# Performance work log

Measured on AMD Instinct MI355X. Metric: run time of the kernel, lower is better.

The kernel has to match this reference:

```python
"""Hybrid decoder trunk: 4 interleaved layers alternating stick-breaking attention (even layers)
and sliding-window GQA with attention sinks (odd layers). Each layer is wrapped in a macaron pair of
half-step SwiGLU FFNs, and every sub-layer is pre-RMSNorm.

Inputs:  x (BATCH, SEQ, D_MODEL) float32, positions (BATCH, SEQ) int32, plus per-layer weights.
Output:  (BATCH, SEQ, D_MODEL).
"""
import jax, jax.numpy as jnp
from jax import lax
import numpy as np

D_MODEL = 1024
BATCH = 8
SEQ = 4096
DEPTH = 4

HEAD_DIM = 64
SB_HEADS = D_MODEL // HEAD_DIM
SW_Q_HEADS = D_MODEL // HEAD_DIM
SW_KV_HEADS = max(1, SW_Q_HEADS // 8)
SW_GROUP = SW_Q_HEADS // SW_KV_HEADS
SW_IN = (SW_Q_HEADS + 2 * SW_KV_HEADS) * HEAD_DIM
WINDOW = 128
BLOCK = 128
ROPE_THETA = 500000.0
ROT_DIM = HEAD_DIM // 4
D_FF = ((8 * D_MODEL // 3 + 255) // 256) * 256
N_MIXERS = 2
N_SB_LAYERS = (DEPTH + 1) // 2
N_SW_LAYERS = DEPTH // 2
EPS = 1e-6


def rms_norm(x, gain):
    xf = x.astype(jnp.float32)
    y = xf * lax.rsqrt(jnp.mean(xf * xf, axis=-1, keepdims=True) + EPS)
    return (y * gain.astype(jnp.float32)).astype(x.dtype)


def swiglu(h, w_gate_up, w_down):
    gate, up = jnp.split(h @ w_gate_up, 2, axis=-1)
    return (jax.nn.silu(gate) * up) @ w_down


def rope_angles(positions):
    inv_freq = ROPE_THETA ** (-jnp.arange(0, ROT_DIM, 2, dtype=jnp.float32) / ROT_DIM)
    ang = positions.astype(jnp.float32)[..., None] * inv_freq
    return jnp.cos(ang), jnp.sin(ang)


def apply_partial_rope(x, cos, sin):
    half = ROT_DIM // 2
    x1 = x[..., :half].astype(jnp.float32)
    x2 = x[..., half:ROT_DIM].astype(jnp.float32)
    rot = jnp.concatenate([x1 * cos - x2 * sin, x2 * cos + x1 * sin], axis=-1).astype(x.dtype)
    return jnp.concatenate([rot, x[..., ROT_DIM:]], axis=-1)


def stick_breaking_attention(h, w_in, w_out):
    b, s, _ = h.shape
    q, k, v = jnp.split(h @ w_in, 3, axis=-1)
    q = q.reshape(b, s, SB_HEADS, HEAD_DIM).transpose(0, 2, 1, 3)
    k = k.reshape(b, s, SB_HEADS, HEAD_DIM).transpose(0, 2, 1, 3)
    v = v.reshape(b, s, SB_HEADS, HEAD_DIM).transpose(0, 2, 1, 3)
    scale = HEAD_DIM ** -0.5
    outs = []
    for blk in range(s // BLOCK):
        t0 = blk * BLOCK
        kv_len = t0 + BLOCK
        qb = q[:, :, t0:kv_len]
        kb = k[:, :, :kv_len]
        vb = v[:, :, :kv_len]
        z = jnp.einsum('bhtd,bhsd->bhts', qb, kb).astype(jnp.float32) * scale
        causal = (np.arange(kv_len)[None, :] < (t0 + np.arange(BLOCK))[:, None])
        log_beta = jax.nn.log_sigmoid(z)
        log_keep = jnp.where(causal, log_beta - z, 0.0)
        later = lax.cumsum(log_keep, axis=3, reverse=True) - log_keep
        weights = jnp.where(causal, jnp.exp(log_beta + later), 0.0)
        outs.append(jnp.einsum('bhts,bhsd->bhtd', weights.astype(vb.dtype), vb))
    o = jnp.concatenate(outs, axis=2).transpose(0, 2, 1, 3).reshape(b, s, SB_HEADS * HEAD_DIM)
    return o @ w_out


def sliding_window_attention(h, positions, w_in, w_out, q_gain, k_gain, sinks):
    b, s, _ = h.shape
    nb = s // BLOCK
    qkv = h @ w_in
    nq = SW_Q_HEADS * HEAD_DIM
    nk = SW_KV_HEADS * HEAD_DIM
    q = qkv[..., :nq].reshape(b, s, SW_KV_HEADS, SW_GROUP, HEAD_DIM)
    k = qkv[..., nq:nq + nk].reshape(b, s, SW_KV_HEADS, HEAD_DIM)
    v = qkv[..., nq + nk:].reshape(b, s, SW_KV_HEADS, HEAD_DIM)
    q = rms_norm(q, q_gain)
    k = rms_norm(k, k_gain)
    cos, sin = rope_angles(positions)
    q = apply_partial_rope(q, cos[:, :, None, None, :], sin[:, :, None, None, :])
    k = apply_partial_rope(k, cos[:, :, None, :], sin[:, :, None, :])
    pad = jnp.zeros((b, BLOCK, SW_KV_HEADS, HEAD_DIM), k.dtype)
    k_pad = jnp.concatenate([pad, k], axis=1).reshape(b, nb + 1, BLOCK, SW_KV_HEADS, HEAD_DIM)
    v_pad = jnp.concatenate([pad, v], axis=1).reshape(b, nb + 1, BLOCK, SW_KV_HEADS, HEAD_DIM)
    k_band = jnp.concatenate([k_pad[:, :-1], k_pad[:, 1:]], axis=2)
    v_band = jnp.concatenate([v_pad[:, :-1], v_pad[:, 1:]], axis=2)
    qb = q.reshape(b, nb, BLOCK, SW_KV_HEADS, SW_GROUP, HEAD_DIM)
    scores = jnp.einsum('bntkgd,bnskd->bnkgts', qb, k_band).astype(jnp.float32) * (HEAD_DIM ** -0.5)
    blk_start = np.arange(nb)[:, None, None] * BLOCK
    q_pos = blk_start + np.arange(BLOCK)[None, :, None]
    k_pos = blk_start - BLOCK + np.arange(2 * BLOCK)[None, None, :]
    mask = (k_pos >= 0) & (k_pos <= q_pos) & (q_pos - k_pos < WINDOW)
    scores = jnp.where(mask[None, :, None, None], scores, -jnp.inf)
    sink = sinks.astype(jnp.float32).reshape(SW_KV_HEADS, SW_GROUP)[None, None, :, :, None, None]
    m = jnp.maximum(jnp.max(scores, axis=-1, keepdims=True), sink)
    p = jnp.exp(scores - m)
    probs = p / (jnp.sum(p, axis=-1, keepdims=True) + jnp.exp(sink - m))
    o = jnp.einsum('bnkgts,bnskd->bntkgd', probs.astype(v_band.dtype), v_band)
    return o.reshape(b, s, SW_Q_HEADS * HEAD_DIM) @ w_out


def setup_inputs(seed: int = 0) -> dict:
    key = jax.random.key(seed)
    ks = jax.random.split(key, 14)
    f32 = jnp.float32
    x = jax.random.normal(ks[0], (BATCH, SEQ, D_MODEL), f32)
    offsets = jax.random.randint(ks[1], (BATCH, 1), 0, 1024, dtype=jnp.int32)
    positions = offsets + jnp.arange(SEQ, dtype=jnp.int32)[None, :]
    norm_gains = 1.0 + 0.02 * jax.random.normal(ks[2], (DEPTH, 3, D_MODEL), f32)
    ffn_w_gate_up = jax.random.normal(ks[3], (DEPTH, 2, D_MODEL, 2 * D_FF), f32) * D_MODEL ** -0.5
    ffn_w_down = jax.random.normal(ks[4], (DEPTH, 2, D_FF, D_MODEL), f32) * D_FF ** -0.5
    sb_w_in = jax.random.normal(ks[5], (N_SB_LAYERS, D_MODEL, 3 * SB_HEADS * HEAD_DIM), f32) * D_MODEL ** -0.5
    sb_w_out = jax.random.normal(ks[6], (N_SB_LAYERS, SB_HEADS * HEAD_DIM, D_MODEL), f32) * (SB_HEADS * HEAD_DIM) ** -0.5
    sw_w_in = jax.random.normal(ks[7], (N_SW_LAYERS, D_MODEL, SW_IN), f32) * D_MODEL ** -0.5
    sw_w_out = jax.random.normal(ks[8], (N_SW_LAYERS, SW_Q_HEADS * HEAD_DIM, D_MODEL), f32) * (SW_Q_HEADS * HEAD_DIM) ** -0.5
    sw_q_gain = 1.0 + 0.02 * jax.random.normal(ks[9], (N_SW_LAYERS, HEAD_DIM), f32)
    sw_k_gain = 1.0 + 0.02 * jax.random.normal(ks[10], (N_SW_LAYERS, HEAD_DIM), f32)
    sw_sinks = 0.5 * jax.random.normal(ks[11], (N_SW_LAYERS, SW_Q_HEADS), f32)
    return {'x': x, 'positions': positions, 'norm_gains': norm_gains,
            'ffn_w_gate_up': ffn_w_gate_up, 'ffn_w_down': ffn_w_down,
            'sb_w_in': sb_w_in, 'sb_w_out': sb_w_out,
            'sw_w_in': sw_w_in, 'sw_w_out': sw_w_out,
            'sw_q_gain': sw_q_gain, 'sw_k_gain': sw_k_gain, 'sw_sinks': sw_sinks}


def reference(x, positions, norm_gains, ffn_w_gate_up, ffn_w_down, sb_w_in, sb_w_out,
              sw_w_in, sw_w_out, sw_q_gain, sw_k_gain, sw_sinks):
    for i in range(DEPTH):
        slot = i // N_MIXERS
        x = x + 0.5 * swiglu(rms_norm(x, norm_gains[i, 0]), ffn_w_gate_up[i, 0], ffn_w_down[i, 0])
        h = rms_norm(x, norm_gains[i, 1])
        if i % N_MIXERS == 0:
            x = x + stick_breaking_attention(h, sb_w_in[slot], sb_w_out[slot])
        else:
            x = x + sliding_window_attention(h, positions, sw_w_in[slot], sw_w_out[slot],
                                             sw_q_gain[slot], sw_k_gain[slot], sw_sinks[slot])
        x = x + 0.5 * swiglu(rms_norm(x, norm_gains[i, 2]), ffn_w_gate_up[i, 1], ffn_w_down[i, 1])
    return x
```

## Files before the change

### kernel.hip

```cpp
#include <hip/hip_runtime.h>
#include <hip/hip_cooperative_groups.h>
#include <cstdio>
#include <cstdint>
namespace cg = cooperative_groups;
namespace pg8 {
#define PG8_LAS __attribute__((address_space(3)))
typedef unsigned short bf16_t;
typedef short bf16x8 __attribute__((ext_vector_type(8)));
typedef float f32x4 __attribute__((ext_vector_type(4)));
typedef unsigned u32x4 __attribute__((ext_vector_type(4)));
constexpr int BM = 256, BK = 64, HALF = 128, HTB = HALF * BK * 2  , STAGE_BYTES = 8 * HTB, NXCD = 8, WGM = 8;

__host__ __device__ __forceinline__ int lds_byte(int r, int c) { const int st = (r >> 4) * 2 + (c >> 5), rr = r & 15, cc = c & 31, ob = rr * 64 + cc * 2; return st * 1024 + (ob ^ (((ob >> 9) & 1) << 5)); }
__host__ __device__ __forceinline__ void stage_rc(int b, int& R, int& C) { const int st = b / 1024, sb = b % 1024, swz = sb ^ (((sb >> 9) & 1) << 5); R = (st >> 1) * 16 + swz / 64; C = (st & 1) * 32 + (swz % 64) / 2; }
__host__ __device__ __forceinline__ int perm32(int rho) { const int n = rho >> 4, i = rho & 15; return 8 * (i >> 2) + 4 * n + (i & 3); }

struct Unit { int pm, pn; };
struct Gemm { const bf16_t* A; const bf16_t* Bt; int M, N, K; };

struct StaticOrder {
    int nM, nN, nwg, G, c;
    __host__ __device__ void init(int M, int N, int G_, int c_) { nM = M / BM; nN = N / BM; nwg = nM * nN; G = G_; c = c_; }
    __host__ __device__ bool next(int i, Unit& u) const {
        const long L = (long)i * G + c; if (L >= nwg) return false;
        int wgid = (int)L; { const int q = nwg / NXCD, r = nwg % NXCD, xcd = wgid % NXCD, off = wgid / NXCD; wgid = (xcd < r ? xcd * (q + 1) : r * (q + 1) + (xcd - r) * q) + off; }
        const int nig = WGM * nN, gid = wgid / nig, fm = gid * WGM, gsz = (nM - fm) < WGM ? (nM - fm) : WGM;
        u.pm = fm + ((wgid % nig) % gsz); u.pn = (wgid % nig) / gsz; return true;
    }
    __device__ __forceinline__ void a_ready(const Unit&) const {}
    __device__ __forceinline__ void done(const Unit&) const {}
};

__device__ __forceinline__ unsigned cvt_pk_bf16(float lo, float hi) { unsigned r; asm volatile("v_cvt_pk_bf16_f32 %0, %1, %2" : "=v"(r) : "v"(lo), "v"(hi)); return r; }
typedef unsigned u32x4e __attribute__((ext_vector_type(4)));
constexpr float RMS_EPS = 1e-6f;
__device__ __forceinline__ float shx(float v, int lane, int m) { return __builtin_bit_cast(float, __builtin_amdgcn_ds_bpermute((lane ^ m) << 2, __builtin_bit_cast(int, v))); }
__device__ __forceinline__ float row_rstd(const float* part, int row) {
    const f32x4* p = (const f32x4*)(part + (size_t)row * 16);
    const f32x4 a = p[0], b = p[1], c = p[2], d = p[3];
    const float s = ((a[0] + a[1]) + (a[2] + a[3])) + ((b[0] + b[1]) + (b[2] + b[3])) + ((c[0] + c[1]) + (c[2] + c[3])) + ((d[0] + d[1]) + (d[2] + d[3]));
    return __builtin_amdgcn_rsqf(s * (1.0f / 1024.0f) + RMS_EPS);
}
__device__ __forceinline__ float silu_mul(float g, float u) { return g * u * __builtin_amdgcn_rcpf(1.0f + __builtin_amdgcn_exp2f(-1.4426950408889634f * g)); }

struct RstdTab { const PG8_LAS float* tab; int p0, p1, p2, p3;
    __device__ __forceinline__ const PG8_LAS float* rows(int pm) const { const int slot = pm == p0 ? 0 : pm == p1 ? 1 : pm == p2 ? 2 : 3; return tab + slot * 256; } };
struct EpiAct {
    static constexpr bool PERM = true, AFTER_DRAIN = false;
    bf16_t* O; int ldo; RstdTab rt;
    __device__ __forceinline__ void operator()(const f32x4 (&acc)[2][2][4][2], const Unit& u, int wr, int wc, int fr, int fq) const {
        const int row0 = u.pm * BM + wr * 64 + fr, col0 = u.pn * HALF + wc * 32 + 8 * fq;
        float rsv[8]; { const PG8_LAS float* t_ = rt.rows(u.pm) + wr * 64 + fr;
#pragma unroll
            for (int it = 0; it < 8; ++it) rsv[it] = t_[(it >> 2) * HALF + (it & 3) * 16]; }
#pragma unroll
        for (int ai = 0; ai < 2; ++ai)
#pragma unroll
            for (int m = 0; m < 4; ++m) {
                const int row = row0 + ai * HALF + m * 16; const float rs = rsv[ai * 4 + m];
                const f32x4 g0 = acc[ai][0][m][0] * rs, g1 = acc[ai][0][m][1] * rs, u0 = acc[ai][1][m][0] * rs, u1 = acc[ai][1][m][1] * rs;
                u32x4e w;
                w.x = cvt_pk_bf16(silu_mul(g0[0], u0[0]), silu_mul(g0[1], u0[1])); w.y = cvt_pk_bf16(silu_mul(g0[2], u0[2]), silu_mul(g0[3], u0[3]));
                w.z = cvt_pk_bf16(silu_mul(g1[0], u1[0]), silu_mul(g1[1], u1[1])); w.w = cvt_pk_bf16(silu_mul(g1[2], u1[2]), silu_mul(g1[3], u1[3]));
                *(u32x4e*)(O + (size_t)row * ldo + col0) = w;
            }
    }
};
struct EpiStore {
    static constexpr bool PERM = true, AFTER_DRAIN = false;
    bf16_t* O; int ldo; RstdTab rt; int qcols; float qscale;
    __device__ __forceinline__ void operator()(const f32x4 (&acc)[2][2][4][2], const Unit& u, int wr, int wc, int fr, int fq) const {
        const int row0 = u.pm * BM + wr * 64 + fr, col0 = u.pn * BM + wc * 32 + 8 * fq;
        const float cs = (u.pn * BM < qcols) ? qscale : 1.0f;
        float rsv[8]; { const PG8_LAS float* t_ = rt.rows(u.pm) + wr * 64 + fr;
#pragma unroll
            for (int it = 0; it < 8; ++it) rsv[it] = t_[(it >> 2) * HALF + (it & 3) * 16] * cs; }
#pragma unroll
        for (int ai = 0; ai < 2; ++ai)
#pragma unroll
            for (int m = 0; m < 4; ++m) {
                const int row = row0 + ai * HALF + m * 16; const float rs = rsv[ai * 4 + m];
#pragma unroll
                for (int bj = 0; bj < 2; ++bj) {
                    const f32x4 v0 = acc[ai][bj][m][0] * rs, v1 = acc[ai][bj][m][1] * rs; u32x4e w;
                    w.x = cvt_pk_bf16(v0[0], v0[1]); w.y = cvt_pk_bf16(v0[2], v0[3]); w.z = cvt_pk_bf16(v1[0], v1[1]); w.w = cvt_pk_bf16(v1[2], v1[3]);
                    { const int col = col0 + bj * HALF; *(u32x4e*)(O + ((size_t)((row >> 12) * (ldo >> 6) + (col >> 6)) * 4096 + (row & 4095)) * 64 + (col & 63)) = w; }
                }
            }
    }
};
__device__ __forceinline__ float bfl(unsigned w) { return __builtin_bit_cast(float, w << 16); }
__device__ __forceinline__ float bfh(unsigned w) { return __builtin_bit_cast(float, w & 0xffff0000u); }
typedef unsigned u32x2e __attribute__((ext_vector_type(2)));
typedef float f32x2e __attribute__((ext_vector_type(2)));
__device__ __forceinline__ unsigned lo8_pack(float a, float b, float c, float d) { int w = __builtin_amdgcn_cvt_pk_fp8_f32(a, b, 0, false); w = __builtin_amdgcn_cvt_pk_fp8_f32(c, d, w, true); return (unsigned)w; }
struct EpiRes {
    static constexpr bool PERM = true, AFTER_DRAIN = false;
    bf16_t* XH; unsigned char* XL; float* part; float* OUT; float alpha;
    __device__ __forceinline__ void operator()(const f32x4 (&acc)[2][2][4][2], const Unit& u, int wr, int wc, int fr, int fq) const {
        const int row0 = u.pm * BM + wr * 64 + fr, col0 = u.pn * BM + wc * 32 + 8 * fq;
        bf16_t* const xh_ = XH; unsigned char* const xl_ = XL; float* const part_ = part; const float alpha_ = alpha; float* const out_ = OUT;
        constexpr int ER_DEPTH = 4;
        float ssv[8];
        u32x4e hb[ER_DEPTH][2]; u32x2e lb[ER_DEPTH][2];
#define ER_LOAD(it_, buf_) do { const size_t o_ = (size_t)(row0 + ((it_) >> 2) * HALF + ((it_) & 3) * 16) * 1024 + col0; \
            hb[buf_][0] = *(const u32x4e*)(xh_ + o_); lb[buf_][0] = *(const u32x2e*)(xl_ + o_); hb[buf_][1] = *(const u32x4e*)(xh_ + o_ + HALF); lb[buf_][1] = *(const u32x2e*)(xl_ + o_ + HALF); } while (0)
#pragma unroll
        for (int it = 0; it < ER_DEPTH - 1; ++it) ER_LOAD(it, it);
#pragma unroll
        for (int it = 0; it < 8; ++it) {
            const int cur = it % ER_DEPTH, ai = it >> 2, m = it & 3;
            if (it + ER_DEPTH - 1 < 8) ER_LOAD(it + ER_DEPTH - 1, (it + ER_DEPTH - 1) % ER_DEPTH);
            asm volatile("" ::: "memory");
            const int row = row0 + ai * HALF + m * 16; float ss = 0.f;
#pragma unroll
            for (int bj = 0; bj < 2; ++bj) {
                const u32x4e hw = hb[cur][bj]; const u32x2e lw = lb[cur][bj];
                const f32x2e l0 = __builtin_amdgcn_cvt_pk_f32_fp8((int)lw.x, false), l1 = __builtin_amdgcn_cvt_pk_f32_fp8((int)lw.x, true), l2 = __builtin_amdgcn_cvt_pk_f32_fp8((int)lw.y, false), l3 = __builtin_amdgcn_cvt_pk_f32_fp8((int)lw.y, true);
                constexpr float IS = 1.0f / 256.0f;
                f32x4 x0 = {fmaf(l0[0], IS, bfl(hw.x)), fmaf(l0[1], IS, bfh(hw.x)), fmaf(l1[0], IS, bfl(hw.y)), fmaf(l1[1], IS, bfh(hw.y))};
                f32x4 x1 = {fmaf(l2[0], IS, bfl(hw.z)), fmaf(l2[1], IS, bfh(hw.z)), fmaf(l3[0], IS, bfl(hw.w)), fmaf(l3[1], IS, bfh(hw.w))};
                x0 += acc[ai][bj][m][0] * alpha_; x1 += acc[ai][bj][m][1] * alpha_;
                const size_t o = (size_t)row * 1024 + col0 + bj * HALF;
                if (out_) { *(f32x4*)(out_ + o) = x0; *(f32x4*)(out_ + o + 4) = x1; }
                else {
                    ss += (x0[0] * x0[0] + x0[1] * x0[1]) + (x0[2] * x0[2] + x0[3] * x0[3]) + (x1[0] * x1[0] + x1[1] * x1[1]) + (x1[2] * x1[2] + x1[3] * x1[3]);
                    u32x4e w; w.x = cvt_pk_bf16(x0[0], x0[1]); w.y = cvt_pk_bf16(x0[2], x0[3]); w.z = cvt_pk_bf16(x1[0], x1[1]); w.w = cvt_pk_bf16(x1[2], x1[3]);
                    u32x2e v; v.x = lo8_pack((x0[0] - bfl(w.x)) * 256.0f, (x0[1] - bfh(w.x)) * 256.0f, (x0[2] - bfl(w.y)) * 256.0f, (x0[3] - bfh(w.y)) * 256.0f);
                    v.y = lo8_pack((x1[0] - bfl(w.z)) * 256.0f, (x1[1] - bfh(w.z)) * 256.0f, (x1[2] - bfl(w.w)) * 256.0f, (x1[3] - bfh(w.w)) * 256.0f);
                    *(u32x4e*)(xh_ + o) = w; *(u32x2e*)(xl_ + o) = v;
                }
            }
            ssv[it] = ss;
        }
#undef ER_LOAD
        if (!out_) {
            const int ln = fr + 16 * fq;
#pragma unroll
            for (int it = 0; it < 8; ++it) ssv[it] += shx(ssv[it], ln, 16);
#pragma unroll
            for (int it = 0; it < 8; ++it) ssv[it] += shx(ssv[it], ln, 32);
            if (fq == 0) {
#pragma unroll
                for (int it = 0; it < 8; ++it) part_[(size_t)(row0 + (it >> 2) * HALF + (it & 3) * 16) * 16 + u.pn * 4 + wc] = ssv[it];
            }
        }
    }
};
template <class Epi, class Sched, bool ALIGN_EPI = false, bool SP2 = false>
__device__ __forceinline__ void gemm_phase(PG8_LAS unsigned char* lds, const Gemm g, const Sched& S, const Epi& E) {
    int tid_ = threadIdx.x; asm volatile("" : "+v"(tid_));
    const int tid = tid_, wid = __builtin_amdgcn_readfirstlane(tid >> 6), lane = tid & 63, wr = wid >> 2, wc = wid & 3, fr = lane & 15, fq = lane >> 4;
    const int K = g.K, nt = K / BK;
    unsigned voffA[2], voffB[2];
#pragma unroll
    for (int i = 0; i < 2; ++i) { int R, C; stage_rc(tid * 16 + i * 8192, R, C); const int Rb = Epi::PERM ? ((R & ~31) + perm32(R & 31)) : R;
        voffA[i] = (unsigned)(R * K + C) * 2u; voffB[i] = (unsigned)(Rb * K + C) * 2u; }
    const size_t kstep = (size_t)(BK * 2);
    const size_t hstep = (size_t)HALF * K * 2;
    const size_t tstep = 2 * hstep;
    const unsigned ldsw = (unsigned)wid * 1024u;
    const int aoff = lds_byte(wr * 64 + fr, fq * 8), boff = lds_byte(wc * 32 + fr, fq * 8);
#define PG8_SA(b, h) (((b) * 2 + (h)) * HTB)
#define PG8_SB(b, h) ((4 + (b) * 2 + (h)) * HTB)
#define PG8_STAGE(bufoff, gbase, voff) do { _Pragma("unroll") for (int _i = 0; _i < 2; ++_i) \
        __builtin_amdgcn_global_load_lds((const unsigned*)((const char*)(gbase) + (voff)[_i]), (PG8_LAS unsigned*)(lds + (bufoff) + ldsw + _i * 8192), 16, 0, 0); } while (0)
#define PG8_LDA(dst, b, h) do { _Pragma("unroll") for (int m = 0; m < 4; ++m) _Pragma("unroll") for (int k = 0; k < 2; ++k) dst[m][k] = *(const PG8_LAS bf16x8*)(lds + PG8_SA(b, h) + aoff + m * 2048 + k * 1024); } while (0)
#define PG8_LDB(dst, b, h) do { _Pragma("unroll") for (int n = 0; n < 2; ++n) _Pragma("unroll") for (int k = 0; k < 2; ++k) dst[n][k] = *(const PG8_LAS bf16x8*)(lds + PG8_SB(b, h) + boff + n * 2048 + k * 1024); } while (0)
#define PG8_MMA(ai, bj, At, Bt) do { __builtin_amdgcn_s_setprio(1); _Pragma("unroll") for (int m = 0; m < 4; ++m) _Pragma("unroll") for (int n = 0; n < 2; ++n) _Pragma("unroll") for (int k = 0; k < 2; ++k) \
        acc[ai][bj][m][n] = __builtin_amdgcn_mfma_f32_16x16x32_bf16(Bt[n][k], At[m][k], acc[ai][bj][m][n], 0, 0, 0); __builtin_amdgcn_s_setprio(0); } while (0)
// ... 83 lines not shown
    if constexpr (!ALIGN_EPI) { if (wr == 0) PG8_BAR; }
    PG8_BAR;
    if constexpr (Epi::AFTER_DRAIN) { E.fused(acc, cur, wr, wc, fr, fq, lds, wid, lane); S.done(cur); }
#undef PG8_SA
#undef PG8_SB
#undef PG8_STAGE
#undef PG8_LDA
#undef PG8_LDB
#undef PG8_MMA
#undef PG8_WAIT_V
#undef PG8_WAIT_L
#undef PG8_BAR
#undef PG8_SCHED
}
}

#define LAS __attribute__((address_space(3)))
typedef unsigned short bf16;
typedef unsigned v4u __attribute__((ext_vector_type(4)));
typedef float f32x4 __attribute__((ext_vector_type(4)));
constexpr int NWAVES = 8, NTHR = 512;
constexpr int BATCH = 8, SEQ = 4096, D = 1024, M = BATCH * SEQ, FF = 2816, NGU = 2 * FF, DEPTH = 4;
constexpr int SBN = 3072, SWN = 1280, HD = 64;
constexpr size_t MiB = 1u << 20;
constexpr size_t WS_WGU = 0;
constexpr size_t WS_WD = WS_WGU + 88 * MiB;
constexpr size_t WS_SBIN = WS_WD + 44 * MiB;
constexpr size_t WS_SBOUT = WS_SBIN + 12 * MiB;
constexpr size_t WS_SWIN = WS_SBOUT + 4 * MiB;
constexpr size_t WS_SWOUT = WS_SWIN + 5 * MiB;
constexpr size_t WS_XB = WS_SWOUT + 4 * MiB;
constexpr size_t WS_XL = WS_XB + 64 * MiB;
constexpr size_t WS_PART = WS_XL + 64 * MiB;
constexpr size_t WS_ROPE = WS_PART + 2 * MiB;
constexpr size_t WS_SMALL = WS_ROPE + 2 * MiB;
constexpr size_t WS_ACT = WS_SMALL + 1 * MiB;
constexpr size_t WS_QKV = WS_ACT;
constexpr size_t WS_O = WS_QKV + 192 * MiB;
constexpr size_t WS_CTL = WS_O + 64 * MiB;
constexpr size_t CTL_ZERO_BYTES = 16384;
constexpr size_t WS_END = WS_CTL + 1 * MiB;
constexpr int MISC_OFF = 147456 - 256;
constexpr int LDS_BYTES = 147456;

__device__ __forceinline__ unsigned f2bf(float f) { unsigned u = __builtin_bit_cast(unsigned, f); return (u + 0x7fffu + ((u >> 16) & 1u)) >> 16; }
__device__ __forceinline__ unsigned pk2(float lo, float hi) { return f2bf(lo) | (f2bf(hi) << 16); }
__device__ __forceinline__ float bf_lo(unsigned w) { return __uint_as_float(w << 16); }
__device__ __forceinline__ float bf_hi(unsigned w) { return __uint_as_float(w & 0xffff0000u); }
#define LDS_WAIT() asm volatile("s_waitcnt lgkmcnt(0)" ::: "memory")
__device__ __forceinline__ float wave_sum(float v) {
#pragma unroll
    for (int o = 1; o < 64; o <<= 1) v += __shfl_xor(v, o);
    return v;
}

struct Args {
    const float* x; const int* pos; const float* gains; const float* wgu; const float* wd; const float* sbin; const float* sbout;
    const float* swin; const float* swout; const float* qg; const float* kg; const float* sinks;
    float* out; unsigned char* ws; int ph_lo, ph_hi;
};

__device__ __forceinline__ void transpose_item(const float* W, int K, int N, bf16* WT, int out_row, const float* gain, LAS float* scr, int k0, int n0, int lane) {
    const int r4 = lane >> 4, c4 = (lane & 15) * 4;
    f32x4 wv[16];
#pragma unroll
    for (int i = 0; i < 16; ++i) wv[i] = *(const f32x4*)(W + (size_t)(k0 + 4 * i + r4) * N + n0 + c4);
#pragma unroll
    for (int i = 0; i < 16; ++i) { const int kk = 4 * i + r4; f32x4 v = wv[i]; if (gain) v *= gain[k0 + kk];
        LAS float* d = scr + kk * 65 + c4; d[0] = v[0]; d[1] = v[1]; d[2] = v[2]; d[3] = v[3]; }
    LDS_WAIT(); asm volatile("" ::: "memory");
    const int c = lane & 7;
#pragma unroll
    for (int j = 0; j < 8; ++j) { const int n = (lane >> 3) + 8 * j; const LAS float* s = scr + (8 * c) * 65 + n;
        v4u o; o.x = pk2(s[0 * 65], s[1 * 65]); o.y = pk2(s[2 * 65], s[3 * 65]); o.z = pk2(s[4 * 65], s[5 * 65]); o.w = pk2(s[6 * 65], s[7 * 65]);
        *(v4u*)(WT + (size_t)(out_row + n) * K + k0 + 8 * c) = o; }
    LDS_WAIT(); asm volatile("" ::: "memory");
}
constexpr int IT_GU = (D / 64) * (NGU / 64), IT_DN = (FF / 64) * (D / 64), IT_SBI = (D / 64) * (SBN / 64), IT_SQ = (D / 64) * (D / 64), IT_SWI = (D / 64) * (SWN / 64);
constexpr int IT_END_GU = 8 * IT_GU, IT_END_DN = IT_END_GU + 8 * IT_DN, IT_END_SBI = IT_END_DN + 2 * IT_SBI, IT_END_SBO = IT_END_SBI + 2 * IT_SQ, IT_END_SWI = IT_END_SBO + 2 * IT_SWI, IT_END = IT_END_SWI + 2 * IT_SQ;
__device__ __forceinline__ void prologue(const Args& a, LAS unsigned char* lds, int wave, int lane) {
    LAS float* scr = (LAS float*)(lds + wave * 16640);
    const int gw = blockIdx.x * NWAVES + wave, NGW = gridDim.x * NWAVES;
    unsigned char* ws = a.ws;
    for (int itf = gw; itf < IT_END; itf += NGW) {
        const int it = IT_END - 1 - itf;
        const float* W; bf16* WT; const float* gain = nullptr; int K = D, N, mode = 0, r;
        if (it < IT_END_GU) { const int mi = it / IT_GU; r = it % IT_GU; W = a.wgu + (size_t)mi * D * NGU; WT = (bf16*)(ws + WS_WGU) + (size_t)mi * NGU * D; N = NGU; mode = 1; gain = a.gains + (size_t)((mi >> 1) * 3 + 2 * (mi & 1)) * D; }
        else if (it < IT_END_DN) { const int q = it - IT_END_GU, mi = q / IT_DN; r = q % IT_DN; W = a.wd + (size_t)mi * FF * D; WT = (bf16*)(ws + WS_WD) + (size_t)mi * D * FF; K = FF; N = D; }
        else if (it < IT_END_SBI) { const int q = it - IT_END_DN, s = q / IT_SBI; r = q % IT_SBI; W = a.sbin + (size_t)s * D * SBN; WT = (bf16*)(ws + WS_SBIN) + (size_t)s * SBN * D; N = SBN; gain = a.gains + (size_t)((2 * s) * 3 + 1) * D; }
        else if (it < IT_END_SBO) { const int q = it - IT_END_SBI, s = q / IT_SQ; r = q % IT_SQ; W = a.sbout + (size_t)s * D * D; WT = (bf16*)(ws + WS_SBOUT) + (size_t)s * D * D; N = D; }
        else if (it < IT_END_SWI) { const int q = it - IT_END_SBO, s = q / IT_SWI; r = q % IT_SWI; W = a.swin + (size_t)s * D * SWN; WT = (bf16*)(ws + WS_SWIN) + (size_t)s * SWN * D; N = SWN; gain = a.gains + (size_t)((2 * s + 1) * 3 + 1) * D; }
        else { const int q = it - IT_END_SWI, s = q / IT_SQ; r = q % IT_SQ; W = a.swout + (size_t)s * D * D; WT = (bf16*)(ws + WS_SWOUT) + (size_t)s * D * D; N = D; }
        const int nblk = N / 64, kb = r / nblk, nb = r % nblk, n0 = 64 * nb;
        int orow = n0;
        if (mode == 1) { const int j = n0 < FF ? n0 : n0 - FF; orow = (j / 128) * 256 + (n0 < FF ? 0 : 128) + (j % 128); }
        transpose_item(W, K, N, WT, orow, gain, scr, 64 * kb, n0, lane);
    }
    if (blockIdx.x == 0 && wave == 0) { float* sm = (float*)(ws + WS_SMALL); sm[lane] = a.qg[lane]; sm[64 + lane] = a.qg[64 + lane]; sm[128 + lane] = a.kg[lane]; sm[192 + lane] = a.kg[64 + lane]; if (lane < 32) sm[256 + lane] = a.sinks[lane]; }
    bf16* XB = (bf16*)(ws + WS_XB); unsigned char* XL = ws + WS_XL; float* part = (float*)(ws + WS_PART); float* rope = (float*)(ws + WS_ROPE);
    f32x4 xc[4], xn[4];
    if (gw < M) {
#pragma unroll
        for (int j = 0; j < 4; ++j) xc[j] = ((const f32x4*)(a.x + (size_t)gw * D) + lane)[64 * j]; }
    for (int m = gw; m < M; m += NGW) {
        if (m + NGW < M) {
#pragma unroll
            for (int j = 0; j < 4; ++j) xn[j] = ((const f32x4*)(a.x + (size_t)(m + NGW) * D) + lane)[64 * j]; }
        unsigned long long* b8 = (unsigned long long*)(XB + (size_t)m * D) + lane; unsigned* l8 = (unsigned*)(XL + (size_t)m * D) + lane;
        float s = 0.f;
#pragma unroll
        for (int j = 0; j < 4; ++j) { const f32x4 v = xc[j]; s += (v[0] * v[0] + v[1] * v[1]) + (v[2] * v[2] + v[3] * v[3]);
            const unsigned h0 = pk2(v[0], v[1]), h1 = pk2(v[2], v[3]);
            b8[64 * j] = (unsigned long long)h0 | ((unsigned long long)h1 << 32);
            l8[64 * j] = pg8::lo8_pack((v[0] - bf_lo(h0)) * 256.0f, (v[1] - bf_hi(h0)) * 256.0f, (v[2] - bf_lo(h1)) * 256.0f, (v[3] - bf_hi(h1)) * 256.0f); }
        s = wave_sum(s);
        if (lane < 16) part[(size_t)m * 16 + lane] = lane == 0 ? s : 0.f;
        if (lane < 8) {
            const float invf[8] = {1.0f, 0.1939227432012558f, 0.03760603070259094f, 0.007292664609849453f, 0.0014142135623842478f, 0.00027424818836152554f, 5.318296098266728e-05f, 1.0313386155758053e-05f};
            float fr = invf[0];
#pragma unroll
            for (int i = 1; i < 8; ++i) fr = lane == i ? invf[i] : fr;
            const float ang = (float)a.pos[m] * fr;
            const float k = rintf(ang * 0.15915494309189535f);
            float r = fmaf(-k, 6.2831855f, ang); r = fmaf(-k, -1.7484555e-7f, r);
            const float rev = r * 0.15915494309189535f;
            rope[(size_t)m * 16 + lane] = __builtin_amdgcn_cosf(rev); rope[(size_t)m * 16 + 8 + lane] = __builtin_amdgcn_sinf(rev);
        }
#pragma unroll
        for (int j = 0; j < 4; ++j) xc[j] = xn[j];
    }
}


namespace sbat {
typedef short bf16x8 __attribute__((ext_vector_type(8)));
typedef short s16x4 __attribute__((ext_vector_type(4)));
typedef float f32x16 __attribute__((ext_vector_type(16)));
typedef float f32x2_t __attribute__((ext_vector_type(2)));
typedef __bf16 bf16x2_t __attribute__((ext_vector_type(2)));
typedef unsigned u32x2 __attribute__((ext_vector_type(2)));
__device__ __forceinline__ unsigned cvtpk(float lo, float hi) { f32x2_t v = {lo, hi}; bf16x2_t b = __builtin_convertvector(v, bf16x2_t); return __builtin_bit_cast(unsigned, b); }
constexpr int KROW = 144, VROW = 144, KT_BYTES = 64 * KROW, VT_BYTES = 64 * VROW, BUF_BYTES = KT_BYTES + VT_BYTES;
#define SB_MFMA(a, b, c) __builtin_amdgcn_mfma_f32_32x32x16_bf16((a), (b), (c), 0, 0, 0)
template <bool MASKED>
__device__ __forceinline__ void local_scan(const f32x16& S, float (&d)[16], float& T, int kpos0, int qpos) {
    float kp[16];
#pragma unroll
    for (int r = 0; r < 16; ++r) {
        const float e = __builtin_amdgcn_exp2f(S[r]);
        float k = __builtin_amdgcn_rcpf(1.0f + e);
        if (MASKED) k = (kpos0 + r < qpos) ? k : 1.0f;
        kp[r] = k;
    }
    float c = 1.0f;
#pragma unroll
    for (int r = 15; r >= 0; --r) { const float cn = c * kp[r]; d[r] = c - cn; c = cn; }
    T = c;
}
constexpr int WV_ROW = 80, WV_BUF = 64 * WV_ROW, WK_ROW = 144, WK_BUF = 32 * WK_ROW, WV_BYTES = WV_BUF + WK_BUF;
__device__ __forceinline__ void sb_attn(const bf16* QKV, bf16* O, LAS unsigned char* lds, int tid) {
    const int lane = tid & 63, wave = __builtin_amdgcn_readfirstlane(tid >> 6), l32 = lane & 31, hi = lane >> 5;
    const int vdc = lane & 7, vkg = lane >> 3;
    LAS unsigned char* vimg = lds + wave * WV_BYTES; LAS unsigned char* kimg = vimg + WV_BUF;
    const int gw = blockIdx.x * NWAVES + wave, NGW = gridDim.x * NWAVES;
    for (int u = gw; u < BATCH * 16 * (SEQ / 32); u += NGW) {
        const int qblk = u & 127, bh = u >> 7, b = bh >> 4, h = bh & 15;
        const size_t tok0 = (size_t)b * SEQ;
        const int qr0 = qblk * 32, qpos = qr0 + l32;
        bf16x8 qf[4], kn[4]; v4u vreg[4];
        const bf16* const Qh = QKV + (size_t)(b * 48 + h) * SEQ * 64; const bf16* const Kh = QKV + (size_t)(b * 48 + 16 + h) * SEQ * 64; const bf16* const Vh = QKV + (size_t)(b * 48 + 32 + h) * SEQ * 64;
        { const bf16* qp = Qh + (size_t)(qr0 + l32) * 64 + 8 * hi;
#pragma unroll
          for (int ks = 0; ks < 4; ++ks) qf[ks] = *(const bf16x8*)(qp + 16 * ks); }
#define SBW_LOAD(sb_) do { const bf16* kp_ = Kh + (size_t)(32 * (sb_) + vkg) * 64 + 8 * vdc; \
            _Pragma("unroll") for (int j_ = 0; j_ < 4; ++j_) kn[j_] = *(const bf16x8*)(kp_ + (size_t)(8 * j_) * 64); \
            _Pragma("unroll") for (int i_ = 0; i_ < 4; ++i_) vreg[i_] = *(const v4u*)(Vh + (size_t)(32 * (sb_) + 4 * vkg + i_) * 64 + 8 * vdc); } while (0)
        SBW_LOAD(qblk);
        f32x16 o0, o1;
#pragma unroll
        for (int r = 0; r < 16; ++r) { o0[r] = 0.f; o1[r] = 0.f; }
        float carry = 1.0f;
        int p = 0;
        for (int sb = qblk; sb >= 0; --sb) {
            LAS unsigned char* vb = vimg;
#pragma unroll
            for (int j = 0; j < 4; ++j) *(LAS bf16x8*)(kimg + (8 * (2 * (j & 1) + (vkg >> 2)) + 4 * (j >> 1) + (vkg & 3)) * WK_ROW + 16 * vdc) = kn[j];
#pragma unroll
            for (int j = 0; j < 4; ++j) {
                const unsigned w0 = vreg[0][j], w1 = vreg[1][j], w2 = vreg[2][j], w3 = vreg[3][j];
                const u32x2 e = {(w0 & 0xffffu) | (w1 << 16), (w2 & 0xffffu) | (w3 << 16)};
                const u32x2 o = {(w0 >> 16) | (w1 & 0xffff0000u), (w2 >> 16) | (w3 & 0xffff0000u)};
                *(LAS u32x2*)(vb + (8 * vdc + 2 * j) * WV_ROW + 8 * vkg) = e; *(LAS u32x2*)(vb + (8 * vdc + 2 * j + 1) * WV_ROW + 8 * vkg) = o;
            }
            if (sb > 0) SBW_LOAD(sb - 1);
            f32x16 S;
#pragma unroll
            for (int r = 0; r < 16; ++r) S[r] = 0.f;
#pragma unroll
            for (int ks = 0; ks < 4; ++ks) { const bf16x8 kc = *(const LAS bf16x8*)(kimg + l32 * WK_ROW + 32 * ks + 16 * hi); S = SB_MFMA(kc, qf[ks], S); }
            float d[16], T;
            if (sb == qblk) local_scan<true>(S, d, T, 32 * sb + 16 * hi, qpos); else local_scan<false>(S, d, T, 0, 0);
            unsigned tb = __builtin_bit_cast(unsigned, T);
            asm volatile("" : "+v"(tb));
            const auto sw = __builtin_amdgcn_permlane32_swap(__builtin_bit_cast(unsigned, T), tb, false, false);
            const unsigned ulo = sw[0], uhi = sw[1];
            const float tlo = __builtin_bit_cast(float, ulo), thi = __builtin_bit_cast(float, uhi);
            const float R = hi ? carry : carry * thi;
            carry = carry * (tlo * thi);
            unsigned pw[8];
#pragma unroll
            for (int i = 0; i < 8; ++i) pw[i] = cvtpk(d[2 * i] * R, d[2 * i + 1] * R);
            __builtin_amdgcn_wave_barrier();
#pragma unroll
            for (int kk = 0; kk < 2; ++kk) {
                const v4u pv = {pw[4 * kk], pw[4 * kk + 1], pw[4 * kk + 2], pw[4 * kk + 3]};
                const bf16x8 pb = __builtin_bit_cast(bf16x8, pv);
                const bf16x8 a0 = *(const LAS bf16x8*)(vb + l32 * WV_ROW + (16 * hi + 8 * kk) * 2), a1 = *(const LAS bf16x8*)(vb + (32 + l32) * WV_ROW + (16 * hi + 8 * kk) * 2);
                o0 = SB_MFMA(a0, pb, o0); o1 = SB_MFMA(a1, pb, o1);
            }
            p ^= 1;
            if (__builtin_amdgcn_ballot_w64(carry >= 9.094947017729282e-13f) == 0ull) break;
        }
#undef SBW_LOAD
        { bf16* op = O + (tok0 + qr0 + l32) * D + h * 64 + 4 * hi;
#pragma unroll
          for (int g = 0; g < 4; ++g) {
              const u32x2 a = {cvtpk(o0[4 * g], o0[4 * g + 1]), cvtpk(o0[4 * g + 2], o0[4 * g + 3])}, c = {cvtpk(o1[4 * g], o1[4 * g + 1]), cvtpk(o1[4 * g + 2], o1[4 * g + 3])};
              *(u32x2*)(op + 8 * g) = a; *(u32x2*)(op + 32 + 8 * g) = c; } }
    }
}
}


namespace swat {
using sbat::bf16x8; using sbat::f32x16; using sbat::u32x2; using sbat::cvtpk;
constexpr int KROW = 144, VROW = 520, K_BYTES = 256 * KROW, V_BYTES = 64 * VROW;
__device__ __forceinline__ void halves(float v, float& lo, float& up) {
    unsigned a = __builtin_bit_cast(unsigned, v), b = a; asm volatile("" : "+v"(b));
    const auto r = __builtin_amdgcn_permlane32_swap(a, b, false, false);
    const unsigned r0 = r[0], r1 = r[1];
    lo = __builtin_bit_cast(float, r0); up = __builtin_bit_cast(float, r1);
}
__device__ __forceinline__ void unpack8(const v4u w, float* v) { v[0] = bf_lo(w.x); v[1] = bf_hi(w.x); v[2] = bf_lo(w.y); v[3] = bf_hi(w.y); v[4] = bf_lo(w.z); v[5] = bf_hi(w.z); v[6] = bf_lo(w.w); v[7] = bf_hi(w.w); }
__device__ __forceinline__ void sw_attn(const bf16* QKV, const float* rope, const float* qg, const float* kg, const float* sinks, bf16* O, LAS unsigned char* lds, int tid) {
    const int lane = tid & 63, wave = __builtin_amdgcn_readfirstlane(tid >> 6), l32 = lane & 31, hi = lane >> 5;
    LAS unsigned char* kl = lds; LAS unsigned char* vl = lds + K_BYTES;
    constexpr float QS = 0.125f * 1.4426950408889634f;
    LAS float* gtab = (LAS float*)(lds + K_BYTES + V_BYTES);
    if (tid < 64) { gtab[tid] = qg[tid]; gtab[64 + tid] = kg[tid]; }
    for (int u = blockIdx.x; u < 512; u += gridDim.x) {
        const int blk = u & 31, kvh = (u >> 5) & 1, b = u >> 6;
        const size_t tok0 = (size_t)b * SEQ;
        __syncthreads();
        v4u qraw[4]; f32x4 rraw[4];
#define SW_LOADQ(p_) do { const int T_ = wave + 8 * (p_), tb_ = T_ & 3, hq_ = kvh * 8 + (T_ >> 2); const size_t qrow_ = tok0 + blk * 128 + tb_ * 32 + l32; \
            const bf16* qp_ = QKV + ((size_t)(b * 20 + hq_) * SEQ + blk * 128 + tb_ * 32 + l32) * 64 + 8 * hi; const f32x4* rp_ = (const f32x4*)(rope + qrow_ * 16); \
            _Pragma("unroll") for (int ks_ = 0; ks_ < 4; ++ks_) { qraw[ks_] = *(const v4u*)(qp_ + 16 * ks_); rraw[ks_] = rp_[ks_]; } } while (0)
        SW_LOADQ(0);
        {
            const int row = tid >> 1, half = tid & 1, kpos = blk * 128 - 128 + row;
            v4u outw[4];
            if (kpos >= 0) {
                const bf16* kp = QKV + ((size_t)(b * 20 + 16 + kvh) * SEQ + kpos) * 64 + 32 * half;
                float v[32];
#pragma unroll
                for (int c = 0; c < 4; ++c) unpack8(*(const v4u*)(kp + 8 * c), v + 8 * c);
                float ss = 0.f;
#pragma unroll
                for (int d = 0; d < 32; ++d) ss = fmaf(v[d], v[d], ss);
                ss += pg8::shx(ss, lane, 1);
                const float rs = __builtin_amdgcn_rsqf(ss * (1.0f / 64.0f) + 1e-6f);
#pragma unroll
                for (int d4 = 0; d4 < 8; ++d4) { const f32x4 g4 = *(const LAS f32x4*)(gtab + 64 + 32 * half + 4 * d4); v[4 * d4] *= rs * g4[0]; v[4 * d4 + 1] *= rs * g4[1]; v[4 * d4 + 2] *= rs * g4[2]; v[4 * d4 + 3] *= rs * g4[3]; }
                if (half == 0) { const f32x4* rp4 = (const f32x4*)(rope + (tok0 + kpos) * 16); const f32x4 c0 = rp4[0], c1 = rp4[1], s0 = rp4[2], s1 = rp4[3];
#pragma unroll
                    for (int i = 0; i < 8; ++i) { const float c = i < 4 ? c0[i & 3] : c1[i & 3], sn = i < 4 ? s0[i & 3] : s1[i & 3], x1 = v[i], x2 = v[8 + i]; v[i] = x1 * c - x2 * sn; v[8 + i] = x2 * c + x1 * sn; } }
#pragma unroll
                for (int c = 0; c < 4; ++c) outw[c] = (v4u){cvtpk(v[8 * c], v[8 * c + 1]), cvtpk(v[8 * c + 2], v[8 * c + 3]), cvtpk(v[8 * c + 4], v[8 * c + 5]), cvtpk(v[8 * c + 6], v[8 * c + 7])};
            } else {
#pragma unroll
                for (int c = 0; c < 4; ++c) outw[c] = (v4u){0u, 0u, 0u, 0u};
            }
#pragma unroll
            for (int c = 0; c < 4; ++c) *(LAS v4u*)(kl + row * KROW + 64 * half + 16 * c) = outw[c];
        }
        {
            const int vdc = tid & 7, vkg = tid >> 3, kpos0 = blk * 128 - 128 + 4 * vkg;
            v4u vreg[4];
#pragma unroll
            for (int i = 0; i < 4; ++i) vreg[i] = kpos0 >= 0 ? *(const v4u*)(QKV + ((size_t)(b * 20 + 18 + kvh) * SEQ + kpos0 + i) * 64 + 8 * vdc) : (v4u){0u, 0u, 0u, 0u};
#pragma unroll
            for (int j = 0; j < 4; ++j) {
                const unsigned w0 = vreg[0][j], w1 = vreg[1][j], w2 = vreg[2][j], w3 = vreg[3][j];
                const u32x2 e = {(w0 & 0xffffu) | (w1 << 16), (w2 & 0xffffu) | (w3 << 16)};
                const u32x2 o = {(w0 >> 16) | (w1 & 0xffff0000u), (w2 >> 16) | (w3 & 0xffff0000u)};
                *(LAS u32x2*)(vl + (8 * vdc + 2 * j) * VROW + 8 * vkg) = e; *(LAS u32x2*)(vl + (8 * vdc + 2 * j + 1) * VROW + 8 * vkg) = o;
            }
        }
        __syncthreads();
        for (int p = 0; p < 4; ++p) {
            const int T = wave + 8 * p, tb = T & 3, g = T >> 2, hq = kvh * 8 + g;
            const size_t qrow = tok0 + blk * 128 + tb * 32 + l32;
            bf16x8 qf[4];
            {
                float qv[4][8]; float ss = 0.f;
#pragma unroll
                for (int ks = 0; ks < 4; ++ks) { unpack8(qraw[ks], qv[ks]);
#pragma unroll
                    for (int i = 0; i < 8; ++i) ss = fmaf(qv[ks][i], qv[ks][i], ss); }
                { float lo_, up_; halves(ss, lo_, up_); ss = lo_ + up_; }
                const float rs = __builtin_amdgcn_rsqf(ss * (1.0f / 64.0f) + 1e-6f);
#pragma unroll
                for (int ks = 0; ks < 4; ++ks) { const f32x4 g0 = *(const LAS f32x4*)(gtab + 16 * ks + 8 * hi), g1 = *(const LAS f32x4*)(gtab + 16 * ks + 8 * hi + 4);
#pragma unroll
                    for (int i = 0; i < 8; ++i) qv[ks][i] = qv[ks][i] * rs * (i < 4 ? g0[i & 3] : g1[i & 3]); }
#pragma unroll
                for (int i = 0; i < 8; ++i) { float lo_, up_; const float own = qv[0][i]; halves(own, lo_, up_); const float oth = hi ? lo_ : up_, c = i < 4 ? rraw[0][i & 3] : rraw[1][i & 3], sn = i < 4 ? rraw[2][i & 3] : rraw[3][i & 3]; qv[0][i] = own * c + oth * (hi ? sn : -sn); }
#pragma unroll
                for (int ks = 0; ks < 4; ++ks) { const v4u w = {cvtpk(qv[ks][0] * QS, qv[ks][1] * QS), cvtpk(qv[ks][2] * QS, qv[ks][3] * QS), cvtpk(qv[ks][4] * QS, qv[ks][5] * QS), cvtpk(qv[ks][6] * QS, qv[ks][7] * QS)}; qf[ks] = __builtin_bit_cast(bf16x8, w); }
            }
            if (p < 3) SW_LOADQ(p + 1);
            const float sink = sinks[hq] * 1.4426950408889634f;
            f32x16 s[5]; float mx = sink;
            const float NEG = -__builtin_inff();
#pragma unroll
            for (int js = 0; js < 5; ++js) {
#pragma unroll
                for (int r = 0; r < 16; ++r) s[js][r] = 0.f;
                const bool live = !(blk == 0 && tb + js < 4);
                if (live) {
#pragma unroll
                    for (int ks = 0; ks < 4; ++ks) { const bf16x8 a = *(const LAS bf16x8*)(kl + (32 * (tb + js) + l32) * KROW + 32 * ks + 16 * hi); s[js] = SB_MFMA(a, qf[ks], s[js]); }
#pragma unroll
                    for (int r = 0; r < 16; ++r) {
                        const int kk = (r & 3) + 8 * (r >> 2) + 4 * hi;
                        float v = s[js][r];
                        if (js == 0) v = (kk > l32) ? v : NEG;
                        if (js == 4) v = (kk <= l32) ? v : NEG;
                        s[js][r] = v; mx = fmaxf(mx, v);
                    }
                } else {
#pragma unroll
                    for (int r = 0; r < 16; ++r) s[js][r] = NEG;
                }
                asm volatile("" ::: "memory");
            }
            { float lo_, up_; halves(mx, lo_, up_); mx = fmaxf(lo_, up_); }
            float l = 0.f;
            f32x16 o0, o1;
#pragma unroll
            for (int r = 0; r < 16; ++r) { o0[r] = 0.f; o1[r] = 0.f; }
#pragma unroll
            for (int js = 0; js < 5; ++js) {
                unsigned pw[8];
#pragma unroll
                for (int r = 0; r < 16; r += 2) { const float p0 = __builtin_amdgcn_exp2f(s[js][r] - mx), p1 = __builtin_amdgcn_exp2f(s[js][r + 1] - mx); l += p0 + p1; pw[r >> 1] = cvtpk(p0, p1); }
#pragma unroll
                for (int kk = 0; kk < 2; ++kk) {
                    const v4u pv = {pw[4 * kk], pw[4 * kk + 1], pw[4 * kk + 2], pw[4 * kk + 3]};
// ... 67 lines not shown
    __syncthreads();
    if (threadIdx.x == 0) {
        unsigned* bar = b.bar;
        __builtin_amdgcn_s_waitcnt(0);
        unsigned nloc = b.st[0], nx = b.st[1];
        if (nloc == 0u) { xcd_barrier_complete(bar, b.x, nloc, nx); b.st[0] = nloc; b.st[1] = nx; }
        const unsigned old = xb_add(&bar[XB_XSUB(b.x)], 1u);
        const unsigned gen = old / nloc;
        if (old + 1u == (gen + 1u) * nloc) {
            __builtin_amdgcn_fence(__ATOMIC_RELEASE, "agent");
            asm volatile("s_waitcnt vmcnt(0)" ::: "memory");
            const unsigned og = xb_add(&bar[XB_TOP], 1u);
            const unsigned tg = og / nx;
            if (og + 1u == (tg + 1u) * nx) xb_add(&bar[XB_TOPGEN], 1u);
            else XB_SPIN(xb_ld(&bar[XB_TOPGEN]) == tg, bar);
            __builtin_amdgcn_fence(__ATOMIC_ACQUIRE, "agent");
            xb_add(&bar[XB_XGEN(b.x)], 1u);
            asm volatile("s_waitcnt vmcnt(0)" ::: "memory");
        } else {
            XB_SPIN(xb_ld(&bar[XB_XGEN(b.x)]) == gen, bar);
            __builtin_amdgcn_fence(__ATOMIC_ACQUIRE, "agent");
            asm volatile("s_waitcnt vmcnt(0)" ::: "memory");
        }
    }
    __syncthreads();
}

template <class Sched>
__device__ __forceinline__ pg8::RstdTab fill_rstd_table(const Sched& S, const float* part, LAS unsigned char* lds, int tid) {
    LAS float* tab = (LAS float*)(lds + 131072);
    pg8::RstdTab rt{tab, -1, -1, -1, -1}; int n = 0; pg8::Unit uu;
    for (int i = 0; S.next(i, uu); ++i) {
        if (uu.pm == rt.p0 || uu.pm == rt.p1 || uu.pm == rt.p2 || uu.pm == rt.p3 || n >= 4) continue;
        if (tid < 256) tab[n * 256 + tid] = pg8::row_rstd(part, uu.pm * 256 + tid);
        if (n == 0) rt.p0 = uu.pm; else if (n == 1) rt.p1 = uu.pm; else if (n == 2) rt.p2 = uu.pm; else rt.p3 = uu.pm;
        ++n;
    }
    __syncthreads();
    return rt;
}

constexpr int NPHASES = 1 + 7 * DEPTH;
#ifndef RPT_GU
#define RPT_GU 1
#endif
#ifndef RPT_QKV
#define RPT_QKV 1
#endif
#ifndef RPT_SB
#define RPT_SB 1
#endif
#ifndef RPT_SW
#define RPT_SW 1
#endif
#ifndef RPT_SYNC
#define RPT_SYNC 1
#endif
#ifndef RPT_DOWN
#define RPT_DOWN 1
#endif
#ifndef RPT_WOUT
#define RPT_WOUT 1
#endif
#ifndef RPT_PRO
#define RPT_PRO 1
#endif
__global__ void __launch_bounds__(NTHR, 2) fwd_megakernel(Args a) {
    extern __shared__ __attribute__((aligned(16))) unsigned char lds[];
    cg::grid_group grid = cg::this_grid();
    LAS unsigned char* ldsl = (LAS unsigned char*)lds;
    unsigned char* ws = a.ws;
    bf16* XB = (bf16*)(ws + WS_XB); unsigned char* XL = ws + WS_XL; float* part = (float*)(ws + WS_PART); float* rope = (float*)(ws + WS_ROPE);
    bf16* ACT = (bf16*)(ws + WS_ACT); bf16* QKV = (bf16*)(ws + WS_QKV); bf16* OB = (bf16*)(ws + WS_O);
    volatile LAS unsigned* MISC = (volatile LAS unsigned*)(ldsl + MISC_OFF);
    if (threadIdx.x < 32) MISC[threadIdx.x] = 0u;
    __syncthreads();
    XcdBarrier bar = xcd_barrier_post((unsigned*)(ws + WS_CTL), MISC + 8);
    int ph0 = a.ph_lo; const int ph1 = a.ph_hi;
    float* const outp = a.out;
    if (ph0 == 0) {
        int tid = threadIdx.x; asm volatile("" : "+v"(tid));
        for (int rep = 0; rep < RPT_PRO; ++rep) prologue(a, ldsl, __builtin_amdgcn_readfirstlane(tid >> 6), tid & 63);
        ph0 = 1;
        if (ph1 > NPHASES) grid.sync();
        if (ph0 < ph1) xcd_barrier(bar);
    }
    const float* small = (const float*)(ws + WS_SMALL);
    for (int ph = ph0; ph < ph1; ++ph) {
        int tid = threadIdx.x; asm volatile("" : "+v"(tid));
        {
            const int l = (ph - 1) / 7, k = (ph - 1) % 7, slot = l >> 1; const bool sb = (l & 1) == 0;
            if (k == 0 || k == 5) {
                const int j = k == 0 ? 0 : 1;
                pg8::Gemm g{XB, (const bf16*)(ws + WS_WGU) + (size_t)(l * 2 + j) * NGU * D, M, NGU, D}; pg8::StaticOrder S; S.init(M, NGU, gridDim.x, blockIdx.x);
                const pg8::RstdTab rt = fill_rstd_table(S, part, ldsl, tid);
                pg8::EpiAct E{ACT, FF, rt};
                for (int rep = 0; rep < RPT_GU; ++rep) pg8::gemm_phase<pg8::EpiAct, pg8::StaticOrder, true, true>(ldsl, g, S, E);
            } else if (k == 1 || k == 6) {
                const int j = k == 1 ? 0 : 1;
                pg8::Gemm g{ACT, (const bf16*)(ws + WS_WD) + (size_t)(l * 2 + j) * D * FF, M, D, FF}; pg8::StaticOrder S; S.init(M, D, gridDim.x, blockIdx.x);
                for (int rep = 0; rep < RPT_DOWN; ++rep) { pg8::EpiRes E{XB, XL, part, (ph == NPHASES - 1 && rep == RPT_DOWN - 1) ? outp : nullptr, rep == RPT_DOWN - 1 ? 0.5f : 0.0f};
                pg8::gemm_phase<pg8::EpiRes, pg8::StaticOrder, true, true>(ldsl, g, S, E); }
            } else if (k == 2) {
                const int N = sb ? SBN : SWN;
                pg8::Gemm g{XB, sb ? (const bf16*)(ws + WS_SBIN) + (size_t)slot * SBN * D : (const bf16*)(ws + WS_SWIN) + (size_t)slot * SWN * D, M, N, D};
                pg8::StaticOrder S; S.init(M, N, gridDim.x, blockIdx.x);
                const pg8::RstdTab rt = fill_rstd_table(S, part, ldsl, tid);
                pg8::EpiStore E{QKV, N, rt, sb ? 1024 : 0, 0.125f * 1.4426950408889634f};
                for (int rep = 0; rep < RPT_QKV; ++rep) pg8::gemm_phase<pg8::EpiStore, pg8::StaticOrder, true, true>(ldsl, g, S, E);
            } else if (k == 3) {
                if (sb) { for (int rep = 0; rep < RPT_SB; ++rep) sbat::sb_attn(QKV, OB, ldsl, tid); }
                else for (int rep = 0; rep < RPT_SW; ++rep) swat::sw_attn(QKV, rope, small + slot * HD, small + 128 + slot * HD, small + 256 + slot * 16, OB, ldsl, tid);
            } else {
                pg8::Gemm g{OB, sb ? (const bf16*)(ws + WS_SBOUT) + (size_t)slot * D * D : (const bf16*)(ws + WS_SWOUT) + (size_t)slot * D * D, M, D, D};
                pg8::StaticOrder S; S.init(M, D, gridDim.x, blockIdx.x);
                for (int rep = 0; rep < RPT_WOUT; ++rep) { pg8::EpiRes E{XB, XL, part, nullptr, rep == RPT_WOUT - 1 ? 1.0f : 0.0f};
                pg8::gemm_phase<pg8::EpiRes, pg8::StaticOrder, true, true>(ldsl, g, S, E); }
            }
        }
        if (ph + 1 < ph1) { for (int rep = 0; rep < RPT_SYNC; ++rep) xcd_barrier(bar); }
    }
}

#ifndef MK_PER_PHASE
#define MK_PER_PHASE 0
#endif
extern "C" void kernel_launch(void* const* d_in, const int* in_sizes, int n_in, void* d_out, int out_size, void* d_ws, size_t ws_size, hipStream_t stream) {
    static int grid = 0;
    if (grid == 0) {
        if (n_in != 12 || in_sizes[0] != M * D || out_size != M * D || ws_size < WS_END) { fprintf(stderr, "kernel_launch: unexpected shapes (n_in %d, ws %zu)\n", n_in, ws_size); grid = -1; return; }
        int dev = 0, cus = 0, per_cu = 0;
        hipGetDevice(&dev); hipDeviceGetAttribute(&cus, hipDeviceAttributeMultiprocessorCount, dev);
        if (hipFuncSetAttribute((const void*)fwd_megakernel, hipFuncAttributeMaxDynamicSharedMemorySize, LDS_BYTES) != hipSuccess) { fprintf(stderr, "kernel_launch: hipFuncSetAttribute failed\n"); grid = -1; return; }
        if (hipOccupancyMaxActiveBlocksPerMultiprocessor(&per_cu, (const void*)fwd_megakernel, NTHR, LDS_BYTES) != hipSuccess || per_cu < 1) { fprintf(stderr, "kernel_launch: occupancy query says %d\n", per_cu); per_cu = 1; }
        (void)hipGetLastError();
        grid = cus * 1;
    }
    if (grid < 0) return;
    if (hipMemsetAsync((char*)d_ws + WS_CTL, 0, CTL_ZERO_BYTES, stream) != hipSuccess) { fprintf(stderr, "kernel_launch: memset failed\n"); return; }
    Args a{};
    a.x = (const float*)d_in[0]; a.pos = (const int*)d_in[1]; a.gains = (const float*)d_in[2]; a.wgu = (const float*)d_in[3]; a.wd = (const float*)d_in[4];
    a.sbin = (const float*)d_in[5]; a.sbout = (const float*)d_in[6]; a.swin = (const float*)d_in[7]; a.swout = (const float*)d_in[8];
    a.qg = (const float*)d_in[9]; a.kg = (const float*)d_in[10]; a.sinks = (const float*)d_in[11];
    a.out = (float*)d_out; a.ws = (unsigned char*)d_ws;
#if MK_PER_PHASE
    for (int ph = 0; ph < NPHASES; ++ph) { a.ph_lo = ph; a.ph_hi = ph + 1; hipLaunchKernelGGL(fwd_megakernel, dim3(grid), dim3(NTHR), LDS_BYTES, stream, a); }
#else
    a.ph_lo = 0; a.ph_hi = NPHASES;
    void* args[] = {&a};
    hipError_t e = hipLaunchCooperativeKernel((const void*)fwd_megakernel, dim3(grid), dim3(NTHR), args, LDS_BYTES, stream);
    if (e != hipSuccess) fprintf(stderr, "cooperative launch failed: %s (grid %d)\n", hipGetErrorString(e), grid);
#endif
}
```

Before: 5.704 ms.

## Mix epilogue compiler fences, permlane32-swap stores, prologue order and sync tweaks

Adds compiler memory fences after epilogue stores in the activation and QKV epilogues. Changes the prologue weight-transpose loop back to forward iteration order. Rewrites the stick-breaking attention output store to use permlane32_swap so each lane writes 16-byte vectors instead of 8-byte ones. In the sliding-window K path, reads the k-gain and rope tables directly from global memory instead of an LDS staged table. Replaces the XCD barrier after the prologue with a full grid sync. These are several loosely related tweaks to store width, scheduling and synchronisation, each with small effect. The k-gain read now comes from global memory on every element, and the grid sync may cost more than the barrier it replaces.

```diff
diff --git a/kernel.hip b/kernel.hip
--- a/kernel.hip
+++ b/kernel.hip
@@ -63,6 +63,7 @@
                 w.x = cvt_pk_bf16(silu_mul(g0[0], u0[0]), silu_mul(g0[1], u0[1])); w.y = cvt_pk_bf16(silu_mul(g0[2], u0[2]), silu_mul(g0[3], u0[3]));
                 w.z = cvt_pk_bf16(silu_mul(g1[0], u1[0]), silu_mul(g1[1], u1[1])); w.w = cvt_pk_bf16(silu_mul(g1[2], u1[2]), silu_mul(g1[3], u1[3]));
                 *(u32x4e*)(O + (size_t)row * ldo + col0) = w;
+                asm volatile("" ::: "memory");
             }
     }
 };
@@ -86,6 +87,7 @@
                     w.x = cvt_pk_bf16(v0[0], v0[1]); w.y = cvt_pk_bf16(v0[2], v0[3]); w.z = cvt_pk_bf16(v1[0], v1[1]); w.w = cvt_pk_bf16(v1[2], v1[3]);
                     { const int col = col0 + bj * HALF; *(u32x4e*)(O + ((size_t)((row >> 12) * (ldo >> 6) + (col >> 6)) * 4096 + (row & 4095)) * 64 + (col & 63)) = w; }
                 }
+                asm volatile("" ::: "memory");
             }
     }
 };
@@ -335,8 +337,7 @@
     LAS float* scr = (LAS float*)(lds + wave * 16640);
     const int gw = blockIdx.x * NWAVES + wave, NGW = gridDim.x * NWAVES;
     unsigned char* ws = a.ws;
-    for (int itf = gw; itf < IT_END; itf += NGW) {
-        const int it = IT_END - 1 - itf;
+    for (int it = gw; it < IT_END; it += NGW) {
         const float* W; bf16* WT; const float* gain = nullptr; int K = D, N, mode = 0, r;
         if (it < IT_END_GU) { const int mi = it / IT_GU; r = it % IT_GU; W = a.wgu + (size_t)mi * D * NGU; WT = (bf16*)(ws + WS_WGU) + (size_t)mi * NGU * D; N = NGU; mode = 1; gain = a.gains + (size_t)((mi >> 1) * 3 + 2 * (mi & 1)) * D; }
         else if (it < IT_END_DN) { const int q = it - IT_END_GU, mi = q / IT_DN; r = q % IT_DN; W = a.wd + (size_t)mi * FF * D; WT = (bf16*)(ws + WS_WD) + (size_t)mi * D * FF; K = FF; N = D; }
@@ -475,11 +476,20 @@
             if (__builtin_amdgcn_ballot_w64(carry >= 9.094947017729282e-13f) == 0ull) break;
         }
 #undef SBW_LOAD
-        { bf16* op = O + (tok0 + qr0 + l32) * D + h * 64 + 4 * hi;
-#pragma unroll
-          for (int g = 0; g < 4; ++g) {
-              const u32x2 a = {cvtpk(o0[4 * g], o0[4 * g + 1]), cvtpk(o0[4 * g + 2], o0[4 * g + 3])}, c = {cvtpk(o1[4 * g], o1[4 * g + 1]), cvtpk(o1[4 * g + 2], o1[4 * g + 3])};
-              *(u32x2*)(op + 8 * g) = a; *(u32x2*)(op + 32 + 8 * g) = c; } }
+        {
+            bf16* op = O + (tok0 + qr0 + l32) * D + h * 64 + 8 * hi;
+#pragma unroll
+            for (int oh = 0; oh < 2; ++oh)
+#pragma unroll
+                for (int k = 0; k < 2; ++k) {
+                    const f32x16& ov = oh ? o1 : o0; const int g = 2 * k;
+                    unsigned a0 = cvtpk(ov[4 * g], ov[4 * g + 1]), a1 = cvtpk(ov[4 * g + 2], ov[4 * g + 3]), b0 = cvtpk(ov[4 * g + 4], ov[4 * g + 5]), b1 = cvtpk(ov[4 * g + 6], ov[4 * g + 7]);
+                    const auto r0 = __builtin_amdgcn_permlane32_swap(a0, b0, false, false); a0 = r0[0]; b0 = r0[1];
+                    const auto r1 = __builtin_amdgcn_permlane32_swap(a1, b1, false, false); a1 = r1[0]; b1 = r1[1];
+                    const v4u w = {a0, a1, b0, b1};
+                    *(v4u*)(op + 32 * oh + 16 * k) = w;
+                }
+        }
     }
 }
 }
@@ -500,7 +510,7 @@
     LAS unsigned char* kl = lds; LAS unsigned char* vl = lds + K_BYTES;
     constexpr float QS = 0.125f * 1.4426950408889634f;
     LAS float* gtab = (LAS float*)(lds + K_BYTES + V_BYTES);
-    if (tid < 64) { gtab[tid] = qg[tid]; gtab[64 + tid] = kg[tid]; }
+    if (tid < 64) gtab[tid] = qg[tid];
     for (int u = blockIdx.x; u < 512; u += gridDim.x) {
         const int blk = u & 31, kvh = (u >> 5) & 1, b = u >> 6;
         const size_t tok0 = (size_t)b * SEQ;
@@ -524,10 +534,10 @@
                 ss += pg8::shx(ss, lane, 1);
                 const float rs = __builtin_amdgcn_rsqf(ss * (1.0f / 64.0f) + 1e-6f);
 #pragma unroll
-                for (int d4 = 0; d4 < 8; ++d4) { const f32x4 g4 = *(const LAS f32x4*)(gtab + 64 + 32 * half + 4 * d4); v[4 * d4] *= rs * g4[0]; v[4 * d4 + 1] *= rs * g4[1]; v[4 * d4 + 2] *= rs * g4[2]; v[4 * d4 + 3] *= rs * g4[3]; }
-                if (half == 0) { const f32x4* rp4 = (const f32x4*)(rope + (tok0 + kpos) * 16); const f32x4 c0 = rp4[0], c1 = rp4[1], s0 = rp4[2], s1 = rp4[3];
-#pragma unroll
-                    for (int i = 0; i < 8; ++i) { const float c = i < 4 ? c0[i & 3] : c1[i & 3], sn = i < 4 ? s0[i & 3] : s1[i & 3], x1 = v[i], x2 = v[8 + i]; v[i] = x1 * c - x2 * sn; v[8 + i] = x2 * c + x1 * sn; } }
+                for (int d = 0; d < 32; ++d) v[d] = v[d] * rs * kg[32 * half + d];
+                if (half == 0) { const float* rp = rope + (tok0 + kpos) * 16;
+#pragma unroll
+                    for (int i = 0; i < 8; ++i) { const float c = rp[i], s = rp[8 + i], x1 = v[i], x2 = v[8 + i]; v[i] = x1 * c - x2 * s; v[8 + i] = x2 * c + x1 * s; } }
 #pragma unroll
                 for (int c = 0; c < 4; ++c) outw[c] = (v4u){cvtpk(v[8 * c], v[8 * c + 1]), cvtpk(v[8 * c + 2], v[8 * c + 3]), cvtpk(v[8 * c + 4], v[8 * c + 5]), cvtpk(v[8 * c + 6], v[8 * c + 7])};
             } else {
@@ -761,8 +771,7 @@
         int tid = threadIdx.x; asm volatile("" : "+v"(tid));
         for (int rep = 0; rep < RPT_PRO; ++rep) prologue(a, ldsl, __builtin_amdgcn_readfirstlane(tid >> 6), tid & 63);
         ph0 = 1;
-        if (ph1 > NPHASES) grid.sync();
-        if (ph0 < ph1) xcd_barrier(bar);
+        if (ph0 < ph1) grid.sync();
     }
     const float* small = (const float*)(ws + WS_SMALL);
     for (int ph = ph0; ph < ph1; ++ph) {
```

Result: no change. 5.657 ms (-0.8%).
